# Kernel optimization log

Hardware: AMD Instinct MI355X
Metric: run time of the kernel (lower is better)

## Reference

```python
"""Hybrid diffusion-backbone trunk over latent tokens with an un-noised context prefix.

Inputs:
  x      (BATCH, SEQ, D_MODEL)      noisy latent tokens (flattened GRID_W-wide grid)
  c      (BATCH, D_MODEL)           per-sample conditioning vector (timestep + pooled cond)
  ctx    (BATCH, CTX_LEN, D_MODEL)  context tokens (prefix, no grid)
  c_ctx  (D_MODEL,)                 learned conditioning vector used for context tokens
  per-layer weights stacked on a leading DEPTH axis, final norm gain.
Output:
  (BATCH, SEQ, D_MODEL) latent stream after DEPTH layers and a final RMSNorm.

Each layer: adaLN-modulated RMSNorm -> single combined input projection feeding four
parallel token mixers (bidirectional RG-LRU, 2-D Fourier, multi-scale pooling, short
gated conv) -> per-branch projection to D_MODEL -> per-channel sigmoid-gated sum ->
output projection -> gated residual; then adaLN-modulated RMSNorm -> squared-ReLU MLP
-> gated residual. Context tokens use the same weights, read only context; the RG-LRU
latent scans start from the final context scan state of the same direction.
"""
import jax, jax.numpy as jnp
from jax import lax

D_MODEL = 1024
BATCH = 32
SEQ = 2048
DEPTH = 2

CTX_LEN = 256
GRID_W = 64

D_LRU = 512
LRU_BLOCKS = 8
LRU_BLOCK = D_LRU // LRU_BLOCKS
LRU_CONV = 4
LRU_CONV_LEFT = 2
LRU_C = 8.0
D_FOURIER = 256
D_POOL = 256
POOL_WINDOWS = (2, 4, 8, 16)
POOL_GROUP = D_POOL // len(POOL_WINDOWS)
D_SCONV = 256
SCONV_WIDTH = 3
SCONV_LEFT = 1
N_BRANCH = 4
D_FF = 4 * D_MODEL
N_MOD = 6
EPS = 1e-6

OFF_LRU_X = 0
OFF_LRU_G = OFF_LRU_X + D_LRU
OFF_FOURIER = OFF_LRU_G + D_LRU
OFF_POOL = OFF_FOURIER + D_FOURIER
OFF_SCONV = OFF_POOL + D_POOL
OFF_GATE = OFF_SCONV + 3 * D_SCONV
N_IN = OFF_GATE + N_BRANCH * D_MODEL


def rmsnorm(x, g):
    xf = x.astype(jnp.float32)
    y = xf * lax.rsqrt(jnp.mean(xf * xf, axis=-1, keepdims=True) + EPS)
    return (y * g.astype(jnp.float32)).astype(x.dtype)


def modulate(u, shift, scale):
    return u * (1.0 + scale) + shift


def depthwise_conv(x, w, left):
    k, ch = w.shape
    return lax.conv_general_dilated(
        x, w[:, None, :].astype(x.dtype), window_strides=(1,),
        padding=[(left, k - 1 - left)],
        dimension_numbers=("NWC", "WIO", "NWC"), feature_group_count=ch)


def rglru_bidir(xa, w_a, b_a, w_x, b_x, lam, h0):
    """Two RG-LRU scans (dir 0 forward, dir 1 backward) with separate parameters.
    xa (B, L, D_LRU); w_a, w_x (2, H, bs, bs); b_a, b_x, lam (2, D_LRU); h0 (2, B, D_LRU).
    Returns h (2, B, L, D_LRU) in each direction's scan order (dir 1 is reversed)."""
    bn, length, _ = xa.shape
    xf = xa.astype(jnp.float32)
    xs = jnp.stack([xf, xf[:, ::-1]], axis=0)
    xh = xs.reshape(2, bn, length, LRU_BLOCKS, LRU_BLOCK)
    r = jax.nn.sigmoid(jnp.einsum('dblhi,dhij->dblhj', xh, w_a.astype(jnp.float32))
                       .reshape(2, bn, length, D_LRU) + b_a.astype(jnp.float32)[:, None, None])
    gi = jax.nn.sigmoid(jnp.einsum('dblhi,dhij->dblhj', xh, w_x.astype(jnp.float32))
                        .reshape(2, bn, length, D_LRU) + b_x.astype(jnp.float32)[:, None, None])
    log_a = -LRU_C * r * jax.nn.softplus(-lam.astype(jnp.float32))[:, None, None]
    a = jnp.exp(log_a)
    b = jnp.sqrt(-jnp.expm1(2.0 * log_a)) * (gi * xs)
    b = b.at[:, :, 0].add(a[:, :, 0] * h0)

    def combine(e1, e2):
        a1, b1 = e1
        a2, b2 = e2
        return a1 * a2, a2 * b1 + b2

    _, h = lax.associative_scan(combine, (a, b), axis=2)
    return h


def fourier_mix(u):
    return jnp.fft.fft2(u.astype(jnp.float32), axes=(1, 2), norm="ortho").real.astype(u.dtype)


def multiscale_pool(u, pool_w, pool_scale):
    length = u.shape[2]
    uf = u.astype(jnp.float32)
    cs = jnp.pad(jnp.cumsum(uf, axis=2), ((0, 0), (0, 0), (1, 0), (0, 0)))
    t = jnp.arange(length)
    outs = []
    for gidx, w in enumerate(POOL_WINDOWS):
        lo = jnp.maximum(t - w // 2, 0)
        hi = jnp.minimum(t + w // 2, length)
        sl = slice(gidx * POOL_GROUP, (gidx + 1) * POOL_GROUP)
        csg = cs[..., sl]
        mean = (jnp.take(csg, hi, axis=2) - jnp.take(csg, lo, axis=2)) / (hi - lo).astype(jnp.float32)[:, None]
        outs.append(mean - uf[..., sl])
    p = jnp.concatenate(outs, axis=-1)
    shp = p.shape
    p = jnp.einsum('bnlgi,gij->bnlgj', p.reshape(shp[:-1] + (len(POOL_WINDOWS), POOL_GROUP)),
                   pool_w.astype(jnp.float32)).reshape(shp)
    return (p * pool_scale.astype(jnp.float32)).astype(u.dtype)


def token_mixer(u, pool_rows, h0, w_in, conv_w, conv_b, w_a, b_a, w_x, b_x, lam,
                pool_w, pool_scale, sconv_w, w_br_lru, w_br_fourier, w_br_pool,
                w_br_sconv, w_out):
    """u (B, L, D_MODEL) normalised+modulated tokens of ONE sequence (context or latent).
    Returns mixer output (B, L, D_MODEL) and final RG-LRU states (2, B, D_LRU)."""
    bn, length, _ = u.shape
    z = u @ w_in
    xa = depthwise_conv(z[..., OFF_LRU_X:OFF_LRU_G], conv_w, LRU_CONV_LEFT) + conv_b
    h = rglru_bidir(xa, w_a, b_a, w_x, b_x, lam, h0)
    h_last = h[:, :, -1]
    y_lru = ((h[0] + h[1][:, ::-1]) * jax.nn.gelu(z[..., OFF_LRU_G:OFF_FOURIER].astype(jnp.float32))).astype(u.dtype)
    y_fourier = fourier_mix(z[..., OFF_FOURIER:OFF_POOL])
    zp = z[..., OFF_POOL:OFF_SCONV].reshape(bn, pool_rows, length // pool_rows, D_POOL)
    y_pool = multiscale_pool(zp, pool_w, pool_scale).reshape(bn, length, D_POOL)
    zs = z[..., OFF_SCONV:OFF_GATE]
    gb, gc, hs = zs[..., :D_SCONV], zs[..., D_SCONV:2 * D_SCONV], zs[..., 2 * D_SCONV:]
    y_sconv = gb * depthwise_conv(gc * hs, sconv_w, SCONV_LEFT)
    gates = jax.nn.sigmoid(z[..., OFF_GATE:].reshape(bn, length, N_BRANCH, D_MODEL))
    merged = (gates[:, :, 0] * (y_lru @ w_br_lru)
              + gates[:, :, 1] * (y_fourier @ w_br_fourier)
              + gates[:, :, 2] * (y_pool @ w_br_pool)
              + gates[:, :, 3] * (y_sconv @ w_br_sconv))
    return merged @ w_out, h_last


def sqrelu_mlp(u, w1, w2):
    return jnp.square(jax.nn.relu(u @ w1)) @ w2


def setup_inputs(seed: int = 0) -> dict:
    key = jax.random.key(seed)
    ks = jax.random.split(key, 32)

    def nrm(k, shape, scale):
        return jax.random.normal(k, shape, jnp.float32) * scale

    u_lam = jax.random.uniform(ks[14], (DEPTH, 2, D_LRU), jnp.float32, 0.9, 0.999)
    a_lam = u_lam ** (1.0 / LRU_C)
    return {
        "x": nrm(ks[0], (BATCH, SEQ, D_MODEL), 1.0),
        "c": nrm(ks[1], (BATCH, D_MODEL), 1.0),
        "ctx": nrm(ks[2], (BATCH, CTX_LEN, D_MODEL), 1.0),
        "c_ctx": nrm(ks[3], (D_MODEL,), 1.0),
        "w_mod": nrm(ks[4], (DEPTH, D_MODEL, N_MOD * D_MODEL), 0.5 * D_MODEL ** -0.5),
        "b_mod": nrm(ks[5], (DEPTH, N_MOD * D_MODEL), 0.02),
        "g_norm1": 1.0 + nrm(ks[6], (DEPTH, D_MODEL), 0.02),
        "g_norm2": 1.0 + nrm(ks[7], (DEPTH, D_MODEL), 0.02),
        "w_in": nrm(ks[8], (DEPTH, D_MODEL, N_IN), D_MODEL ** -0.5),
        "lru_conv_w": nrm(ks[9], (DEPTH, LRU_CONV, D_LRU), LRU_CONV ** -0.5),
        "lru_conv_b": nrm(ks[10], (DEPTH, D_LRU), 0.02),
        "lru_w_a": nrm(ks[11], (DEPTH, 2, LRU_BLOCKS, LRU_BLOCK, LRU_BLOCK), LRU_BLOCK ** -0.5),
        "lru_b_a": nrm(ks[12], (DEPTH, 2, D_LRU), 0.1),
        "lru_w_x": nrm(ks[13], (DEPTH, 2, LRU_BLOCKS, LRU_BLOCK, LRU_BLOCK), LRU_BLOCK ** -0.5),
        "lru_b_x": nrm(ks[15], (DEPTH, 2, D_LRU), 0.1),
        "lru_lam": jnp.log(a_lam) - jnp.log1p(-a_lam),
        "pool_w": nrm(ks[16], (DEPTH, len(POOL_WINDOWS), POOL_GROUP, POOL_GROUP), POOL_GROUP ** -0.5),
        "pool_scale": 1.0 + nrm(ks[17], (DEPTH, D_POOL), 0.1),
        "sconv_w": nrm(ks[18], (DEPTH, SCONV_WIDTH, D_SCONV), SCONV_WIDTH ** -0.5),
        "w_br_lru": nrm(ks[19], (DEPTH, D_LRU, D_MODEL), D_LRU ** -0.5),
        "w_br_fourier": nrm(ks[20], (DEPTH, D_FOURIER, D_MODEL), D_FOURIER ** -0.5),
        "w_br_pool": nrm(ks[21], (DEPTH, D_POOL, D_MODEL), D_POOL ** -0.5),
        "w_br_sconv": nrm(ks[22], (DEPTH, D_SCONV, D_MODEL), D_SCONV ** -0.5),
        "w_out": nrm(ks[23], (DEPTH, D_MODEL, D_MODEL), D_MODEL ** -0.5),
        "w_ff1": nrm(ks[24], (DEPTH, D_MODEL, D_FF), D_MODEL ** -0.5),
        "w_ff2": nrm(ks[25], (DEPTH, D_FF, D_MODEL), D_FF ** -0.5),
        "g_final": 1.0 + nrm(ks[26], (D_MODEL,), 0.02),
    }


def reference(x, c, ctx, c_ctx, w_mod, b_mod, g_norm1, g_norm2, w_in, lru_conv_w, lru_conv_b,
              lru_w_a, lru_b_a, lru_w_x, lru_b_x, lru_lam, pool_w, pool_scale, sconv_w,
              w_br_lru, w_br_fourier, w_br_pool, w_br_sconv, w_out, w_ff1, w_ff2, g_final):
    bn = x.shape[0]
    rows = x.shape[1] // GRID_W
    for l in range(DEPTH):
        mixer_params = (w_in[l], lru_conv_w[l], lru_conv_b[l], lru_w_a[l], lru_b_a[l],
                        lru_w_x[l], lru_b_x[l], lru_lam[l], pool_w[l], pool_scale[l], sconv_w[l],
                        w_br_lru[l], w_br_fourier[l], w_br_pool[l], w_br_sconv[l], w_out[l])
        mod = (jax.nn.silu(c) @ w_mod[l] + b_mod[l]).reshape(bn, N_MOD, 1, D_MODEL)
        mod_c = (jax.nn.silu(c_ctx) @ w_mod[l] + b_mod[l]).reshape(N_MOD, D_MODEL)
        uc = modulate(rmsnorm(ctx, g_norm1[l]), mod_c[0], mod_c[1])
        h_zero = jnp.zeros((2, bn, D_LRU), jnp.float32)
        if l < DEPTH - 1:
            yc, h_ctx = token_mixer(uc, 1, h_zero, *mixer_params)
            ctx = ctx + mod_c[2] * yc
            ctx = ctx + mod_c[5] * sqrelu_mlp(
                modulate(rmsnorm(ctx, g_norm2[l]), mod_c[3], mod_c[4]), w_ff1[l], w_ff2[l])
        else:
            xa_c = depthwise_conv(uc @ w_in[l][:, OFF_LRU_X:OFF_LRU_G], lru_conv_w[l], LRU_CONV_LEFT) + lru_conv_b[l]
            h_ctx = rglru_bidir(xa_c, lru_w_a[l], lru_b_a[l], lru_w_x[l], lru_b_x[l], lru_lam[l], h_zero)[:, :, -1]
        ux = modulate(rmsnorm(x, g_norm1[l]), mod[:, 0], mod[:, 1])
        yx, _ = token_mixer(ux, rows, h_ctx, *mixer_params)
        x = x + mod[:, 2] * yx
        x = x + mod[:, 5] * sqrelu_mlp(
            modulate(rmsnorm(x, g_norm2[l]), mod[:, 3], mod[:, 4]), w_ff1[l], w_ff2[l])
    return rmsnorm(x, g_final)
```

## Files before the change

kernel.hip:

```cpp
#include <hip/hip_runtime.h>
#include <hip/hip_cooperative_groups.h>
#include <cstdio>
#include <cstdint>
namespace cg = cooperative_groups;

#ifndef MK_COOP
#define MK_COOP 1
#endif

#define LAS __attribute__((address_space(3)))
typedef unsigned short bf16_t;
typedef short bf16x8 __attribute__((ext_vector_type(8)));
typedef float f32x4 __attribute__((ext_vector_type(4)));
typedef float f32x2 __attribute__((ext_vector_type(2)));
typedef unsigned u32x4 __attribute__((ext_vector_type(4)));
typedef unsigned u32x2 __attribute__((ext_vector_type(2)));

constexpr int NBATCH = 32, SEQ = 2048, CTXL = 256, DM = 1024, DEPTH = 2, DLRU = 512, NIN = 6400, DFF = 4096;
constexpr int NB = 16, NCH = 2;
constexpr int RL = NB * SEQ, RC = NB * CTXL, RT = RL + RC;
constexpr int ZN = 6144, YN = 1280;
constexpr int Z_LG = 512, Z_POOL = 1024, Z_SC = 1280, Z_GATE = 2048;
constexpr int Y_F = 512, Y_POOL = 768, Y_SC = 1024;
constexpr int NSC = 36;
constexpr size_t MiB = 1u << 20;
constexpr size_t WS_CTL = 0, CTL_ZERO_BYTES = 65536;
constexpr size_t WS_MOD = 1 * MiB, WS_WG = 3 * MiB, WS_SUMA = 4 * MiB, WS_SUMH = 7 * MiB, WS_DFTC = 10 * MiB, WS_DFT = 12 * MiB;
constexpr size_t WS_WIN = 28 * MiB, WS_WF = 52 * MiB, WS_WBR = 54 * MiB, WS_WOUT = 60 * MiB, WS_W1 = 64 * MiB, WS_W2 = 80 * MiB;
constexpr size_t WS_CTXW = 96 * MiB, WS_U = 128 * MiB, WS_MRG = 200 * MiB, WS_PT = 272 * MiB, WS_PTC = 304 * MiB, WS_Y = 336 * MiB, WS_Z = 432 * MiB;
constexpr size_t WS_END = WS_Z + (size_t)RT * ZN * 2;
static_assert(WS_END <= 1024 * MiB, "workspace map");
static_assert(WS_Y + (size_t)RT * YN * 2 <= WS_Z && WS_PTC + (size_t)NB * 256 * 4096 * 2 <= WS_Y && WS_MRG + (size_t)RT * DM * 2 <= WS_PT, "workspace map 2");
constexpr int LDS_BYTES = 147456, RING_BYTES = 131072, QSLOT_OFF = LDS_BYTES - 64;
constexpr int NPHASE = 2 + DEPTH * NCH * 9;

__device__ __forceinline__ float bf_lo(unsigned w) { return __uint_as_float(w << 16); }
__device__ __forceinline__ float bf_hi(unsigned w) { return __uint_as_float(w & 0xffff0000u); }
__device__ __forceinline__ unsigned cvt_pk_bf16(float lo, float hi) { unsigned r; asm volatile("v_cvt_pk_bf16_f32 %0, %1, %2" : "=v"(r) : "v"(lo), "v"(hi)); return r; }
__device__ __forceinline__ float sigm(float x) { return __builtin_amdgcn_rcpf(1.0f + __expf(-x)); }
__device__ __forceinline__ float wave_sum(float v) {
#pragma unroll
    for (int o = 1; o < 64; o <<= 1) v += __shfl_xor(v, o);
    return v;
}
#define LDS_WAIT() asm volatile("s_waitcnt lgkmcnt(0)" ::: "memory")

namespace pg8 {
constexpr int BM = 256, BK = 64, HALF = 128, HTB = HALF * BK * 2, STAGE_BYTES = 8 * HTB, NXCD = 8, WGM = 8;
__host__ __device__ __forceinline__ int lds_byte(int r, int c) { const int st = (r >> 4) * 2 + (c >> 5), rr = r & 15, cc = c & 31, ob = rr * 64 + cc * 2; return st * 1024 + (ob ^ (((ob >> 9) & 1) << 5)); }
__host__ __device__ __forceinline__ void stage_rc(int b, int& R, int& C) { const int st = b / 1024, sb = b % 1024, swz = sb ^ (((sb >> 9) & 1) << 5); R = (st >> 1) * 16 + swz / 64; C = (st & 1) * 32 + (swz % 64) / 2; }
__host__ __device__ __forceinline__ int perm32(int rho) { const int n = rho >> 4, i = rho & 15; return 8 * (i >> 2) + 4 * n + (i & 3); }

struct Unit { const char* a; const char* b; char* dst; const char* x0; const char* x1; int nt, seg, ldc; float scale; };
struct Gemm { int lda, ldb; };

__device__ __forceinline__ bool tile_of(long L, int nM, int nN, int& pm, int& pn) {
    const int nwg = nM * nN; if (L >= nwg) return false;
    int wgid = (int)L; { const int q = nwg / NXCD, r = nwg % NXCD, xcd = wgid % NXCD, off = wgid / NXCD; wgid = (xcd < r ? xcd * (q + 1) : r * (q + 1) + (xcd - r) * q) + off; }
    const int nig = WGM * nN, gid = wgid / nig, fm = gid * WGM, gsz = (nM - fm) < WGM ? (nM - fm) : WGM;
    pm = fm + ((wgid % nig) % gsz); pn = (wgid % nig) / gsz; return true;
}

struct EpiBf {
    static constexpr bool PERM = true;
    int act;
    __device__ __forceinline__ bool operator()(f32x4 (&acc)[2][2][4][2], const Unit& u, int wr, int wc, int fr, int fq) const {
        bf16_t* base = (bf16_t*)u.dst + (size_t)(wr * 64 + fr) * u.ldc + wc * 32 + 8 * fq;
        const float sc = u.scale;
#pragma unroll
        for (int ai = 0; ai < 2; ++ai)
#pragma unroll
            for (int m = 0; m < 4; ++m) { bf16_t* rowp = base + (size_t)(ai * HALF + m * 16) * u.ldc;
#pragma unroll
                for (int bj = 0; bj < 2; ++bj) { f32x4 v0 = acc[ai][bj][m][0], v1 = acc[ai][bj][m][1];
                    if (act == 1) {
#pragma unroll
                        for (int e = 0; e < 4; ++e) { const float a = fmaxf(v0[e], 0.f), b = fmaxf(v1[e], 0.f); v0[e] = a * a; v1[e] = b * b; } }
                    v0 = v0 * sc; v1 = v1 * sc;
                    u32x4 w; w.x = cvt_pk_bf16(v0[0], v0[1]); w.y = cvt_pk_bf16(v0[2], v0[3]); w.z = cvt_pk_bf16(v1[0], v1[1]); w.w = cvt_pk_bf16(v1[2], v1[3]);
                    *(u32x4*)(rowp + bj * HALF) = w; } }
        return true;
    }
};
struct EpiRes {
    static constexpr bool PERM = false;
    __device__ __forceinline__ bool operator()(f32x4 (&acc)[2][2][4][2], const Unit& u, int wr, int wc, int fr, int fq) const {
        const float* gv = (const float*)u.x1 + wc * 32 + 4 * fq;
        f32x4 g[2][2];
#pragma unroll
        for (int bj = 0; bj < 2; ++bj)
#pragma unroll
            for (int n = 0; n < 2; ++n) g[bj][n] = *(const f32x4*)(gv + bj * HALF + n * 16);
        const size_t o0 = (size_t)(wr * 64 + fr) * DM + wc * 32 + 4 * fq;
        const float* bs = (const float*)u.x0 + o0; float* od = (float*)u.dst + o0;
#pragma unroll
        for (int ai = 0; ai < 2; ++ai)
#pragma unroll
            for (int m = 0; m < 4; ++m) { const size_t off = (size_t)(ai * HALF + m * 16) * DM;
#pragma unroll
                for (int bj = 0; bj < 2; ++bj)
#pragma unroll
                    for (int n = 0; n < 2; ++n) { const f32x4 b = *(const f32x4*)(bs + off + bj * HALF + n * 16); *(f32x4*)(od + off + bj * HALF + n * 16) = b + g[bj][n] * acc[ai][bj][m][n]; }
                if (m & 1) asm volatile("" ::: "memory"); }
        return true;
    }
};
struct EpiMerge {
    static constexpr bool PERM = true;
    __device__ __forceinline__ void apply(const bool LAST, f32x4 (&acc)[2][2][4][2], const Unit& u, int wr, int wc, int fr, int fq) const {
        const bf16_t* g0 = (const bf16_t*)u.x0 + (size_t)(wr * 64 + fr) * ZN + wc * 32 + 8 * fq;
        bf16_t* base = (bf16_t*)u.dst + (size_t)(wr * 64 + fr) * DM + wc * 32 + 8 * fq;
        const int gboff = LAST ? 0 : DM;
#pragma unroll
        for (int am = 0; am < 4; ++am) { const int ai = am >> 1, m0 = (am & 1) * 2;
            u32x4 ga[2][2], gb[2][2];
#pragma unroll
            for (int mm = 0; mm < 2; ++mm)
#pragma unroll
                for (int bj = 0; bj < 2; ++bj) { const bf16_t* rp = g0 + (size_t)(ai * HALF + (m0 + mm) * 16) * ZN + bj * HALF; ga[mm][bj] = *(const u32x4*)rp; gb[mm][bj] = *(const u32x4*)(rp + gboff); }
#pragma unroll
            for (int mm = 0; mm < 2; ++mm)
#pragma unroll
                for (int bj = 0; bj < 2; ++bj) { const int m = m0 + mm;
                    f32x4 v0 = acc[ai][bj][m][0], v1 = acc[ai][bj][m][1];
#pragma unroll
                    for (int e = 0; e < 4; ++e) {
                        const unsigned wa = ga[mm][bj][e];
                        const float a0 = fminf(fmaxf(bf_lo(wa), -30.f), 30.f), a1 = fminf(fmaxf(bf_hi(wa), -30.f), 30.f);
                        const unsigned wb = gb[mm][bj][e]; const float b0 = fminf(fmaxf(bf_lo(wb), -30.f), 30.f), b1 = fminf(fmaxf(bf_hi(wb), -30.f), 30.f);
                        const float num0 = LAST ? 1.f : 1.f + __expf(-b0), num1 = LAST ? 1.f : 1.f + __expf(-b1);
                        const float f0 = num0 * __builtin_amdgcn_rcpf(1.f + __expf(-a0)), f1 = num1 * __builtin_amdgcn_rcpf(1.f + __expf(-a1));
                        if (e < 2) { v0[2 * e] *= f0; v0[2 * e + 1] *= f1; } else { v1[2 * (e - 2)] *= f0; v1[2 * (e - 2) + 1] *= f1; }
                    }
                    acc[ai][bj][m][0] = v0; acc[ai][bj][m][1] = v1;
                    if (LAST) { u32x4 w; w.x = cvt_pk_bf16(v0[0], v0[1]); w.y = cvt_pk_bf16(v0[2], v0[3]); w.z = cvt_pk_bf16(v1[0], v1[1]); w.w = cvt_pk_bf16(v1[2], v1[3]);
                        *(u32x4*)(base + (size_t)(ai * HALF + m * 16) * DM + bj * HALF) = w; }
                }
            asm volatile("" ::: "memory");
        }
    }
    __device__ __forceinline__ bool operator()(f32x4 (&acc)[2][2][4][2], const Unit& u, int wr, int wc, int fr, int fq) const {
        const bool last = (u.seg == 3); apply(last, acc, u, wr, wc, fr, fq); return last;
    }
};

template <class Epi, class Sched>
__device__ __forceinline__ void gemm_phase(LAS unsigned char* lds, const Gemm g, const Sched& S, const Epi& E, const int tid) {
    const int wid = __builtin_amdgcn_readfirstlane(tid >> 6), lane = tid & 63, wr = wid >> 2, wc = wid & 3, fr = lane & 15, fq = lane >> 4;
    unsigned voffA[2], voffB[2];
#pragma unroll
    for (int i = 0; i < 2; ++i) { int R, C; stage_rc(tid * 16 + i * 8192, R, C); const int Rb = Epi::PERM ? ((R & ~31) + perm32(R & 31)) : R;
        voffA[i] = (unsigned)(R * g.lda + C) * 2u; voffB[i] = (unsigned)(Rb * g.ldb + C) * 2u; }
    const size_t kstep = (size_t)(BK * 2);
    const size_t hstepA = (size_t)HALF * g.lda * 2, hstepB = (size_t)HALF * g.ldb * 2;
    const unsigned ldsw = (unsigned)wid * 1024u;
    const int aoff = lds_byte(wr * 64 + fr, fq * 8), boff = lds_byte(wc * 32 + fr, fq * 8);
#define PG8_SA(b, h) (((b) * 2 + (h)) * HTB)
#define PG8_SB(b, h) ((4 + (b) * 2 + (h)) * HTB)
#define PG8_STAGE(bufoff, gbase, voff) do { _Pragma("unroll") for (int _i = 0; _i < 2; ++_i) \
        __builtin_amdgcn_global_load_lds((const unsigned*)((const char*)(gbase) + (voff)[_i]), (LAS unsigned*)(lds + (bufoff) + ldsw + _i * 8192), 16, 0, 0); } while (0)
#define PG8_LDA(dst, b, h) do { _Pragma("unroll") for (int m = 0; m < 4; ++m) _Pragma("unroll") for (int k = 0; k < 2; ++k) dst[m][k] = *(const LAS bf16x8*)(lds + PG8_SA(b, h) + aoff + m * 2048 + k * 1024); } while (0)
#define PG8_LDB(dst, b, h) do { _Pragma("unroll") for (int n = 0; n < 2; ++n) _Pragma("unroll") for (int k = 0; k < 2; ++k) dst[n][k] = *(const LAS bf16x8*)(lds + PG8_SB(b, h) + boff + n * 2048 + k * 1024); } while (0)
#define PG8_MMA(ai, bj, At, Bt) do { __builtin_amdgcn_s_setprio(1); _Pragma("unroll") for (int m = 0; m < 4; ++m) _Pragma("unroll") for (int n = 0; n < 2; ++n) _Pragma("unroll") for (int k = 0; k < 2; ++k) \
        acc[ai][bj][m][n] = __builtin_amdgcn_mfma_f32_16x16x32_bf16(Bt[n][k], At[m][k], acc[ai][bj][m][n], 0, 0, 0); __builtin_amdgcn_s_setprio(0); } while (0)
#define PG8_WAIT_V(n) asm volatile("s_waitcnt vmcnt(" #n ")" ::: "memory")
#define PG8_WAIT_L(n) asm volatile("s_waitcnt lgkmcnt(" #n ")" ::: "memory")
#define PG8_BAR __builtin_amdgcn_s_barrier()
#define PG8_SCHED __builtin_amdgcn_sched_barrier(0)
    Unit cur, nxt; int ui = 0;
    if (!S.next(0, cur)) return;
    f32x4 acc[2][2][4][2];
#pragma unroll
    for (int a = 0; a < 2; ++a)
#pragma unroll
        for (int b = 0; b < 2; ++b)
#pragma unroll
            for (int m = 0; m < 4; ++m)
#pragma unroll
                for (int n = 0; n < 2; ++n) acc[a][b][m][n] = (f32x4){0.f, 0.f, 0.f, 0.f};
    bf16x8 At[4][2], B0[2][2], B1[2][2];
    const char* cA = cur.a; const char* cB = cur.b;
    PG8_STAGE(PG8_SB(0, 0), cB, voffB); PG8_STAGE(PG8_SB(0, 1), cB + hstepB, voffB); PG8_STAGE(PG8_SA(0, 0), cA, voffA); PG8_STAGE(PG8_SA(0, 1), cA + hstepA, voffA);
    if (wr == 1) PG8_BAR;
    PG8_WAIT_V(2); PG8_BAR;
    PG8_STAGE(PG8_SB(1, 0), cB + kstep, voffB); PG8_STAGE(PG8_SA(1, 0), cA + kstep, voffA); PG8_STAGE(PG8_SB(1, 1), cB + hstepB + kstep, voffB);
    PG8_WAIT_V(6); PG8_BAR;
    for (;;) {
// ... 199 lines not shown
        bf16_t* WG = (bf16_t*)(ws + WS_WG);
        for (int idx = gt; idx < 2 * 8 * 256 * 64; idx += NGT) { const int i = idx & 63, n = (idx >> 6) & 255, h = (idx >> 14) & 7, l = idx >> 17, d = n >> 7, gate = (n >> 6) & 1, j = n & 63;
            const float v = (gate ? A->in[I_WX] : A->in[I_WA])[((size_t)((l * 2 + d) * 8 + h) * 64 + i) * 64 + j];
            WG[idx] = (bf16_t)(cvt_pk_bf16(v, 0.f) & 0xffffu); }
    }
    {
        for (int idx = gt; idx < 2 * 256 * 1024; idx += NGT) { const int n = idx & 1023, i = (idx >> 10) & 255, l = idx >> 18, g = i >> 6, il = i & 63;
            const float* pw = A->in[I_POOLW] + ((size_t)(l * 4 + g) * 64 + il) * 64; const float* ps = A->in[I_POOLS] + l * 256 + g * 64; const float* wb = A->in[I_BRP] + ((size_t)l * 256 + g * 64) * DM + n;
            float s = 0.f;
            for (int j = 0; j < 64; ++j) s += pw[j] * ps[j] * wb[(size_t)j * DM];
            ((bf16_t*)(ws + WS_WBR))[((size_t)l * DM + n) * YN + Y_POOL + i] = (bf16_t)(cvt_pk_bf16(s, 0.f) & 0xffffu); }
    }
    {
        bf16_t* DF = (bf16_t*)(ws + WS_DFT);
        for (int idx = gt; idx < 2048 * 512; idx += NGT) { const int k = idx >> 9, n8 = (idx & 511) * 8; float v[8];
#pragma unroll
            for (int e = 0; e < 8; ++e) { const int np = n8 + e; if (np < 2048) v[e] = cospif((float)((k * np) & 2047) * (1.f / 1024.f)); else v[e] = -sinpif((float)((k * (np - 2048)) & 2047) * (1.f / 1024.f)); }
            u32x4 o; o.x = cvt_pk_bf16(v[0], v[1]); o.y = cvt_pk_bf16(v[2], v[3]); o.z = cvt_pk_bf16(v[4], v[5]); o.w = cvt_pk_bf16(v[6], v[7]);
            *(u32x4*)(DF + (size_t)k * 4096 + n8) = o; }
        bf16_t* DC = (bf16_t*)(ws + WS_DFTC);
        for (int idx = gt; idx < 256 * 64; idx += NGT) { const int k = idx >> 6, n8 = (idx & 63) * 8; float v[8];
#pragma unroll
            for (int e = 0; e < 8; ++e) { const int np = n8 + e; if (np < 256) v[e] = cospif((float)((k * np) & 255) * (1.f / 128.f)); else v[e] = -sinpif((float)((k * (np - 256)) & 255) * (1.f / 128.f)); }
            u32x4 o; o.x = cvt_pk_bf16(v[0], v[1]); o.y = cvt_pk_bf16(v[2], v[3]); o.z = cvt_pk_bf16(v[4], v[5]); o.w = cvt_pk_bf16(v[6], v[7]);
            *(u32x4*)(DC + (size_t)k * 4096 + n8) = o; }
    }
}

__device__ __forceinline__ void norm_phase(ArgP A, int l, int ch, bool second, int G, const int tid) {
    const int lane = tid & 63, wave = tid >> 6;
    unsigned char* ws = A->ws;
    const int nrows = (second && l == 1) ? RL : RT;
    const float* gn = (second ? A->in[I_G2] : A->in[I_G1]) + l * DM;
    const float* MOD = (const float*)(ws + WS_MOD);
    bf16_t* U = (bf16_t*)(ws + WS_U);
    for (int r = blockIdx.x * 8 + wave; r < nrows; r += G * 8) {
        const float* src; int bidx;
        if (r < RL) { const size_t grow = (size_t)ch * RL + r; src = ((!second && l == 0) ? A->in[I_X] : (const float*)A->out) + grow * DM; bidx = ch * NB + (r >> 11); }
        else { const size_t grow = (size_t)ch * RC + (r - RL); src = ((!second && l == 0) ? A->in[I_CTX] : (const float*)(ws + WS_CTXW)) + grow * DM; bidx = 32; }
        const float* sh = MOD + (size_t)((l * 33 + bidx) * 6 + (second ? 3 : 0)) * DM; const float* sc = sh + DM;
        f32x4 v[4]; float s = 0.f;
#pragma unroll
        for (int j = 0; j < 4; ++j) { v[j] = *(const f32x4*)(src + 4 * (lane + 64 * j)); s += (v[j][0] * v[j][0] + v[j][1] * v[j][1]) + (v[j][2] * v[j][2] + v[j][3] * v[j][3]); }
        const float rstd = 1.0f / sqrtf(wave_sum(s) * (1.f / DM) + 1e-6f);
#pragma unroll
        for (int j = 0; j < 4; ++j) { const int col = 4 * (lane + 64 * j);
            const f32x4 gg = *(const f32x4*)(gn + col), s1 = *(const f32x4*)(sc + col), s0 = *(const f32x4*)(sh + col);
            const f32x4 o = (v[j] * rstd) * gg * (s1 + 1.0f) + s0;
            u32x2 w; w.x = cvt_pk_bf16(o[0], o[1]); w.y = cvt_pk_bf16(o[2], o[3]);
            *(u32x2*)(U + (size_t)r * DM + col) = w; }
    }
}
__device__ __forceinline__ void final_norm(ArgP A, int G, const int tid) {
    const int lane = tid & 63, wave = tid >> 6;
    const float* gn = A->in[I_GF];
    for (int r = blockIdx.x * 8 + wave; r < NBATCH * SEQ; r += G * 8) {
        float* p = A->out + (size_t)r * DM;
        f32x4 v[4]; float s = 0.f;
#pragma unroll
        for (int j = 0; j < 4; ++j) { v[j] = *(const f32x4*)(p + 4 * (lane + 64 * j)); s += (v[j][0] * v[j][0] + v[j][1] * v[j][1]) + (v[j][2] * v[j][2] + v[j][3] * v[j][3]); }
        const float rstd = 1.0f / sqrtf(wave_sum(s) * (1.f / DM) + 1e-6f);
#pragma unroll
        for (int j = 0; j < 4; ++j) { const int col = 4 * (lane + 64 * j); const f32x4 gg = *(const f32x4*)(gn + col); *(f32x4*)(p + col) = (v[j] * rstd) * gg; }
    }
}

__device__ __forceinline__ void unpack8(const u32x4 w, float (&f)[8]) {
#pragma unroll
    for (int e = 0; e < 4; ++e) { f[2 * e] = bf_lo(w[e]); f[2 * e + 1] = bf_hi(w[e]); }
}
__device__ __forceinline__ u32x4 pack8(const float (&f)[8]) { u32x4 o; o.x = cvt_pk_bf16(f[0], f[1]); o.y = cvt_pk_bf16(f[2], f[3]); o.z = cvt_pk_bf16(f[4], f[5]); o.w = cvt_pk_bf16(f[6], f[7]); return o; }

__device__ __forceinline__ void lru_item(ArgP A, int l, int it, bool pass2, LAS unsigned char* lds, const int tid) {
    const int lane = tid & 63, wid = tid >> 6;
    unsigned char* ws = A->ws;
    const int head = it & 7, rest = it >> 3;
    int sc, bl;
    if (!pass2 || l == 0) { sc = rest % NSC; bl = rest / NSC; } else { sc = 4 + (rest & 31); bl = rest >> 5; }
    const bool isctx = sc < 4; const int c = isctx ? sc : sc - 4, Lseq = isctx ? CTXL : SEQ, rowbase = isctx ? RL + bl * CTXL : bl * SEQ, t0 = c * 64;
    const bf16_t* Z = (const bf16_t*)(ws + WS_Z);
    LAS float* xaf = (LAS float*)lds;
    LAS bf16_t* xab = (LAS bf16_t*)(lds + 17408);
    LAS float* hbuf = (LAS float*)(lds + 32768);
    {
        const int t = tid >> 3, i8 = (tid & 7) * 8, tok = t0 + t, Cc = head * 64 + i8;
        float acc[8];
        { const f32x4 b0 = *(const f32x4*)(A->in[I_CONVB] + l * DLRU + Cc), b1 = *(const f32x4*)(A->in[I_CONVB] + l * DLRU + Cc + 4);
#pragma unroll
          for (int e = 0; e < 4; ++e) { acc[e] = b0[e]; acc[4 + e] = b1[e]; } }
#pragma unroll
        for (int k = 0; k < 4; ++k) { const int tt = tok + k - 2;
            if (tt >= 0 && tt < Lseq) { float z[8]; unpack8(*(const u32x4*)(Z + (size_t)(rowbase + tt) * ZN + Cc), z);
                const float* cw = A->in[I_CONVW] + (size_t)(l * 4 + k) * DLRU + Cc; const f32x4 c0 = *(const f32x4*)cw, c1 = *(const f32x4*)(cw + 4);
#pragma unroll
                for (int e = 0; e < 4; ++e) { acc[e] += z[e] * c0[e]; acc[4 + e] += z[4 + e] * c1[e]; } } }
        *(LAS f32x4*)(xaf + t * 68 + i8) = (f32x4){acc[0], acc[1], acc[2], acc[3]}; *(LAS f32x4*)(xaf + t * 68 + i8 + 4) = (f32x4){acc[4], acc[5], acc[6], acc[7]};
        *(LAS u32x4*)(xab + t * 72 + i8) = pack8(acc);
    }
    __syncthreads();
    {
        const int d = wid >> 2, g = wid & 3, fr = lane & 15, fq = lane >> 4;
        const bf16_t* wb = (const bf16_t*)(ws + WS_WG) + ((size_t)((l * 8 + head) * 256 + d * 128 + 16 * g + fr)) * 64 + 8 * fq;
        bf16x8 wR[2], wG[2];
#pragma unroll
        for (int ks = 0; ks < 2; ++ks) { wR[ks] = *(const bf16x8*)(wb + 32 * ks); wG[ks] = *(const bf16x8*)(wb + 64 * 64 + 32 * ks); }
        const int cb = head * 64 + 16 * g + 4 * fq;
        const f32x4 ba = *(const f32x4*)(A->in[I_BA] + (l * 2 + d) * DLRU + cb), bxv = *(const f32x4*)(A->in[I_BX] + (l * 2 + d) * DLRU + cb), lam = *(const f32x4*)(A->in[I_LAM] + (l * 2 + d) * DLRU + cb);
        f32x4 sp8;
#pragma unroll
        for (int e = 0; e < 4; ++e) sp8[e] = 8.0f * log1pf(__expf(-lam[e]));
        const int p = (d == 0) ? sc : (isctx ? 3 - c : 4 + 31 - c);
        float* SA = (float*)(ws + WS_SUMA) + ((size_t)(bl * 2 + d) * NSC) * DLRU + cb; float* SH = (float*)(ws + WS_SUMH) + ((size_t)(bl * 2 + d) * NSC) * DLRU + cb;
        f32x4 hin = (f32x4){0.f, 0.f, 0.f, 0.f}, Atot = (f32x4){1.f, 1.f, 1.f, 1.f}, Htot = (f32x4){0.f, 0.f, 0.f, 0.f};
        if (pass2) for (int pp = 0; pp < p; ++pp) { const f32x4 a4 = *(const f32x4*)(SA + (size_t)pp * DLRU), h4 = *(const f32x4*)(SH + (size_t)pp * DLRU); hin = a4 * hin + h4; }
        const int lastl = (lane & 48) | (d ? 0 : 15);
#pragma unroll
        for (int q = 0; q < 4; ++q) { const int tt = d ? 3 - q : q;
            f32x4 aR = (f32x4){0.f, 0.f, 0.f, 0.f}, aG = (f32x4){0.f, 0.f, 0.f, 0.f};
#pragma unroll
            for (int ks = 0; ks < 2; ++ks) { const bf16x8 bfrag = *(const LAS bf16x8*)(xab + (16 * tt + fr) * 72 + 8 * fq + 32 * ks);
                aR = __builtin_amdgcn_mfma_f32_16x16x32_bf16(wR[ks], bfrag, aR, 0, 0, 0); aG = __builtin_amdgcn_mfma_f32_16x16x32_bf16(wG[ks], bfrag, aG, 0, 0, 0); }
            const f32x4 xv = *(const LAS f32x4*)(xaf + (16 * tt + fr) * 68 + 16 * g + 4 * fq);
            f32x4 hv;
#pragma unroll
            for (int e = 0; e < 4; ++e) {
                const float r = sigm(aR[e] + ba[e]), gi = sigm(aG[e] + bxv[e]);
                const float la = -r * sp8[e], a = __expf(la), x2 = -2.0f * la;
                const float om = x2 < 0.1f ? x2 * (1.0f - x2 * (0.5f - x2 * (0.16666667f - x2 * 0.041666668f))) : 1.0f - a * a;
                float Av = a, Bv = sqrtf(om) * gi * xv[e];
#pragma unroll
                for (int off = 1; off < 16; off <<= 1) { const int src = d ? lane + off : lane - off; const float Ap = __shfl(Av, src), Bp = __shfl(Bv, src);
                    const bool valid = d ? (fr + off < 16) : (fr >= off); if (valid) { Bv = Av * Bp + Bv; Av = Av * Ap; } }
                if (pass2) { const float h = Av * hin[e] + Bv; hv[e] = h; hin[e] = __shfl(h, lastl); }
                else { const float AT = __shfl(Av, lastl), BT = __shfl(Bv, lastl); Htot[e] = AT * Htot[e] + BT; Atot[e] = Atot[e] * AT; }
            }
            if (pass2) *(LAS f32x4*)(hbuf + ((d * 64 + 16 * tt + fr) * 68 + 16 * g + 4 * fq)) = hv;
        }
        if (!pass2 && fr == 0) { *(f32x4*)(SA + (size_t)p * DLRU) = Atot; *(f32x4*)(SH + (size_t)p * DLRU) = Htot; }
    }
    if (pass2) {
        __syncthreads();
        const int t = tid >> 3, i8 = (tid & 7) * 8, tok = t0 + t, Cc = head * 64 + i8;
        float zg[8]; unpack8(*(const u32x4*)(Z + (size_t)(rowbase + tok) * ZN + Z_LG + Cc), zg);
        const f32x4 h00 = *(const LAS f32x4*)(hbuf + t * 68 + i8), h01 = *(const LAS f32x4*)(hbuf + t * 68 + i8 + 4), h10 = *(const LAS f32x4*)(hbuf + (64 + t) * 68 + i8), h11 = *(const LAS f32x4*)(hbuf + (64 + t) * 68 + i8 + 4);
        float y[8];
#pragma unroll
        for (int e = 0; e < 8; ++e) { const float hs = e < 4 ? h00[e & 3] + h10[e & 3] : h01[e & 3] + h11[e & 3]; const float x = zg[e];
            const float u2 = 1.5957691216057308f * (x + 0.044715f * x * x * x);
            y[e] = hs * x * sigm(u2); }
        *(u32x4*)((bf16_t*)(ws + WS_Y) + (size_t)(rowbase + tok) * YN + Cc) = pack8(y);
    }
}

__device__ __forceinline__ void seg_decode(int it, int& rowbase, int& s0, int& lob, int& hib, int& Lseq) {
    if (it < 512) { const int bl = it >> 5, sg = it & 31; rowbase = bl * SEQ; s0 = sg * 64; lob = s0; hib = s0 + 64; Lseq = SEQ; }
    else { const int j = it - 512, bl = j >> 2, q = j & 3; rowbase = RL + bl * CTXL; s0 = q * 64; lob = 0; hib = CTXL; Lseq = CTXL; }
}
__device__ __forceinline__ void pool_item(ArgP A, int it, LAS unsigned char* lds, const int tid) {
    unsigned char* ws = A->ws;
    int rowbase, s0, lob, hib, Lseq; seg_decode(it, rowbase, s0, lob, hib, Lseq);
    const bf16_t* Z = (const bf16_t*)(ws + WS_Z);
    LAS float* tile = (LAS float*)lds;
    { const int rr = tid >> 5, c8 = (tid & 31) * 8;
#pragma unroll
      for (int ps = 0; ps < 5; ++ps) { const int jr = ps * 16 + rr, tok = s0 - 8 + jr;
          if (tok >= lob && tok < hib) { float z[8]; unpack8(*(const u32x4*)(Z + (size_t)(rowbase + tok) * ZN + Z_POOL + c8), z);
              *(LAS f32x4*)(tile + jr * 256 + c8) = (f32x4){z[0], z[1], z[2], z[3]}; *(LAS f32x4*)(tile + jr * 256 + c8 + 4) = (f32x4){z[4], z[5], z[6], z[7]}; } } }
    __syncthreads();
    const int chn = tid & 255, half = tid >> 8, w2 = 1 << (chn >> 6);
    bf16_t* Y = (bf16_t*)(ws + WS_Y);
    for (int t = half * 32; t < half * 32 + 32; ++t) { const int tok = s0 + t; const int lo = max(tok - w2, lob), hi = min(tok + w2, hib);
        float s = 0.f; for (int j = lo; j < hi; ++j) s += tile[(j - s0 + 8) * 256 + chn];
        const float pv = s / (float)(hi - lo) - tile[(t + 8) * 256 + chn];
        Y[(size_t)(rowbase + tok) * YN + Y_POOL + chn] = (bf16_t)(cvt_pk_bf16(pv, 0.f) & 0xffffu); }
}
__device__ __forceinline__ void sconv_item(ArgP A, int l, int it, const int tid) {
    unsigned char* ws = A->ws;
    int rowbase, s0, lob, hib, Lseq; seg_decode(it, rowbase, s0, lob, hib, Lseq);
    const bf16_t* Z = (const bf16_t*)(ws + WS_Z);
    const int c8 = (tid & 31) * 8, tr = tid >> 5;
    const float* sw = A->in[I_SCW] + (size_t)l * 3 * 256 + c8;
#pragma unroll
    for (int ps = 0; ps < 4; ++ps) { const int tok = s0 + ps * 16 + tr; float acc[8];
#pragma unroll
        for (int e = 0; e < 8; ++e) acc[e] = 0.f;
#pragma unroll
        for (int dt = -1; dt <= 1; ++dt) { const int tt = tok + dt;
            if (tt >= 0 && tt < Lseq) { float gc[8], hs[8]; const bf16_t* zr = Z + (size_t)(rowbase + tt) * ZN + Z_SC + c8; unpack8(*(const u32x4*)(zr + 256), gc); unpack8(*(const u32x4*)(zr + 512), hs);
                const f32x4 w0 = *(const f32x4*)(sw + (dt + 1) * 256), w1 = *(const f32x4*)(sw + (dt + 1) * 256 + 4);
#pragma unroll
                for (int e = 0; e < 4; ++e) { acc[e] += gc[e] * hs[e] * w0[e]; acc[4 + e] += gc[4 + e] * hs[4 + e] * w1[e]; } } }
        float gb[8]; unpack8(*(const u32x4*)(Z + (size_t)(rowbase + tok) * ZN + Z_SC + c8), gb);
#pragma unroll
        for (int e = 0; e < 8; ++e) acc[e] *= gb[e];
        *(u32x4*)((bf16_t*)(ws + WS_Y) + (size_t)(rowbase + tok) * YN + Y_SC + c8) = pack8(acc); }
}

__device__ __forceinline__ int fetch_item(unsigned* ctr, LAS unsigned char* lds, const int tid) {
    LAS unsigned* slot = (LAS unsigned*)(lds + QSLOT_OFF);
    __syncthreads();
    if (tid == 0) *slot = atomicAdd(ctr, 1u);
    __syncthreads();
    return (int)*slot;
}


#define XB_TMO      128
#define XB_XCNT(j)  (256  + 64 * (j))
#define XB_XSUB(j)  (1280 + 64 * (j))
#define XB_XGEN(j)  (2304 + 64 * (j))
#define XB_TOP      3328
#define XB_TOPGEN   3392
#define XCD_BAR_WORDS 3456
#define XB_SPIN_CAP (1u << 22)
__device__ __forceinline__ unsigned xb_ld(unsigned* p)              { return __hip_atomic_load(p, __ATOMIC_RELAXED, __HIP_MEMORY_SCOPE_AGENT); }
__device__ __forceinline__ unsigned xb_add(unsigned* p, unsigned v) { return __hip_atomic_fetch_add(p, v, __ATOMIC_RELAXED, __HIP_MEMORY_SCOPE_AGENT); }
__device__ __forceinline__ unsigned xb_xcc_id() { return (unsigned)__builtin_amdgcn_s_getreg((3 << 11) | 20) & 0xFu; }
#define XB_SPIN(cond, bar) do { unsigned _sp = 0; while (cond) { __builtin_amdgcn_s_sleep(1); \
    if ((++_sp & 255u) == 0u) { if (xb_ld(&(bar)[XB_TMO])) break; if (_sp > XB_SPIN_CAP) { atomicAdd(&(bar)[XB_TMO], 1u); break; } } } } while (0)
struct XcdBarrier { unsigned* bar; unsigned x; volatile LAS unsigned* st; };
__device__ __forceinline__ XcdBarrier xcd_barrier_post(unsigned* bar, volatile LAS unsigned* st) {
    XcdBarrier b; b.bar = bar; b.x = xb_xcc_id(); b.st = st;
    if (threadIdx.x == 0) (void)xb_add(&bar[XB_XCNT(b.x)], 1u);
    return b;
}
__device__ __forceinline__ void xcd_barrier_complete(unsigned* bar, unsigned x, unsigned& nloc, unsigned& nx) {
    const unsigned G = gridDim.x * gridDim.y * gridDim.z;
    unsigned sum, cnt, mine, sp = 0u;
    for (;;) {
        sum = 0u; cnt = 0u; mine = 0u;
#pragma unroll
        for (unsigned j = 0; j < 16; ++j) { const unsigned c = xb_ld(&bar[XB_XCNT(j)]); sum += c; cnt += (c > 0u) ? 1u : 0u; mine = (j == x) ? c : mine; }
        if (sum == G) break;
        __builtin_amdgcn_s_sleep(1);
        if ((++sp & 255u) == 0u) { if (xb_ld(&bar[XB_TMO])) break; if (sp > XB_SPIN_CAP) { atomicAdd(&bar[XB_TMO], 1u); break; } }
    }
    nloc = mine > 0u ? mine : 1u; nx = cnt > 0u ? cnt : 1u;
}
__device__ __forceinline__ void xcd_barrier(const XcdBarrier& b) {
    asm volatile("s_waitcnt vmcnt(0)" ::: "memory");
    __syncthreads();
    if (threadIdx.x == 0) {
        unsigned* bar = b.bar;
        __builtin_amdgcn_s_waitcnt(0);
        unsigned nloc = b.st[0], nx = b.st[1];
        if (nloc == 0u) { xcd_barrier_complete(bar, b.x, nloc, nx); b.st[0] = nloc; b.st[1] = nx; }
        const unsigned old = xb_add(&bar[XB_XSUB(b.x)], 1u);
        const unsigned gen = old / nloc;
        if (old + 1u == (gen + 1u) * nloc) {
            __builtin_amdgcn_fence(__ATOMIC_RELEASE, "agent");
            asm volatile("s_waitcnt vmcnt(0)" ::: "memory");
            const unsigned og = xb_add(&bar[XB_TOP], 1u);
            const unsigned tg = og / nx;
            if (og + 1u == (tg + 1u) * nx) xb_add(&bar[XB_TOPGEN], 1u);
            else XB_SPIN(xb_ld(&bar[XB_TOPGEN]) == tg, bar);
            __builtin_amdgcn_fence(__ATOMIC_ACQUIRE, "agent");
            xb_add(&bar[XB_XGEN(b.x)], 1u);
            asm volatile("s_waitcnt vmcnt(0)" ::: "memory");
        } else {
            XB_SPIN(xb_ld(&bar[XB_XGEN(b.x)]) == gen, bar);
            __builtin_amdgcn_fence(__ATOMIC_ACQUIRE, "agent");
            asm volatile("s_waitcnt vmcnt(0)" ::: "memory");
        }
    }
    __syncthreads();
}

template <bool COOP>
__global__ void __launch_bounds__(512, 2) fwd_kernel(Args Aparam) {
    extern __shared__ __attribute__((aligned(16))) unsigned char lds_raw[];
    LAS unsigned char* lds = (LAS unsigned char*)lds_raw;
    const int G = gridDim.x;
    ArgP A = (ArgP)__builtin_amdgcn_kernarg_segment_ptr();
    const int ph_lo = A->ph_lo, ph_hi = A->ph_hi;
    XcdBarrier xbar; xbar.bar = nullptr; xbar.x = 0; xbar.st = (volatile LAS unsigned*)(lds + QSLOT_OFF + 16);
    if constexpr (COOP) {
        if (threadIdx.x < 2) xbar.st[threadIdx.x] = 0u;
        __syncthreads();
        xbar = xcd_barrier_post((unsigned*)(A->ws + WS_CTL) + 8192, xbar.st);
    }
    for (int ph = ph_lo; ph < ph_hi; ++ph) {
        asm volatile("" : "+s"(A));
        int tid = threadIdx.x; asm volatile("" : "+v"(tid));
        unsigned* ctl = (unsigned*)(A->ws + WS_CTL);
        if (ph == 0) p0_prologue(A, lds, G, tid);
        else if (ph == NPHASE - 1) final_norm(A, G, tid);
        else {
            const int q = ph - 1, k = q % 9, lc = q / 9, l = lc >> 1, ch = lc & 1;
            if (k == 0 || k == 6) norm_phase(A, l, ch, k == 6, G, tid);
            else if (k == 3) {
                const int total = (l == 0) ? NB * NSC * 8 : NB * 32 * 8;
                for (;;) { const int it = fetch_item(ctl + 64 * ph, lds, tid); if (it >= total) break; lru_item(A, l, it, true, lds, tid); }
            } else {
                Sched S; S.kind = k; S.l = l; S.ch = ch; S.G = G; S.c = (int)blockIdx.x; S.ap = A;
                pg8::Gemm g; g.lda = (k == 2 || k == 8) ? 4096 : (k == 4 ? YN : DM); g.ldb = g.lda;
                if (k == 1 || k == 2 || k == 7) { pg8::EpiBf E; E.act = (k == 7) ? 1 : 0; pg8::gemm_phase<pg8::EpiBf, Sched>(lds, g, S, E, tid); }
                else if (k == 4) { pg8::EpiMerge E; pg8::gemm_phase<pg8::EpiMerge, Sched>(lds, g, S, E, tid); }
                else { pg8::EpiRes E; pg8::gemm_phase<pg8::EpiRes, Sched>(lds, g, S, E, tid); }
                if (k == 2) {
                    const int nseg = (l == 0) ? 576 : 512, n1 = NB * NSC * 8, total = n1 + 2 * nseg;
                    for (;;) { const int it = fetch_item(ctl + 64 * ph, lds, tid); if (it >= total) break;
                        if (it < n1) lru_item(A, l, it, false, lds, tid);
                        else if (it < n1 + nseg) pool_item(A, it - n1, lds, tid);
                        else sconv_item(A, l, it - n1 - nseg, tid); }
                }
            }
        }
        if (ph + 1 < ph_hi) { if constexpr (COOP) { if (ph == 0) cg::this_grid().sync(); else xcd_barrier(xbar); } }
    }
}

extern "C" void kernel_launch(void* const* d_in, const int* in_sizes, int n_in, void* d_out, int out_size, void* d_ws, size_t ws_size, hipStream_t stream) {
    static int grid = 0;
    if (grid == 0) {
        if (n_in != 27 || out_size != NBATCH * SEQ * DM || ws_size < WS_END) { fprintf(stderr, "kernel_launch: unexpected shapes (n_in %d out %d ws %zu)\n", n_in, out_size, ws_size); grid = -1; return; }
        int dev = 0, cus = 0, per_cu = 0;
        hipGetDevice(&dev); hipDeviceGetAttribute(&cus, hipDeviceAttributeMultiprocessorCount, dev);
        hipFuncSetAttribute((const void*)fwd_kernel<true>, hipFuncAttributeMaxDynamicSharedMemorySize, LDS_BYTES);
        hipFuncSetAttribute((const void*)fwd_kernel<false>, hipFuncAttributeMaxDynamicSharedMemorySize, LDS_BYTES);
        hipOccupancyMaxActiveBlocksPerMultiprocessor(&per_cu, (const void*)fwd_kernel<true>, 512, LDS_BYTES);
        (void)hipGetLastError();
        if (per_cu < 1) per_cu = 1;
        grid = cus * 1;
        if (grid <= 0) grid = 256;
    }
    if (grid < 0) return;
    hipMemsetAsync((char*)d_ws + WS_CTL, 0, CTL_ZERO_BYTES, stream);
    Args a{};
    for (int i = 0; i < 27; ++i) a.in[i] = (const float*)d_in[i];
    a.out = (float*)d_out; a.ws = (unsigned char*)d_ws;
#if MK_COOP
    a.ph_lo = 0; a.ph_hi = NPHASE;
    void* args[] = {&a};
    hipError_t e = hipLaunchCooperativeKernel((const void*)fwd_kernel<true>, dim3(grid), dim3(512), args, LDS_BYTES, stream);
    if (e != hipSuccess) fprintf(stderr, "cooperative launch failed: %s (grid %d)\n", hipGetErrorString(e), grid);
#else
    for (int ph = 0; ph < NPHASE; ++ph) { a.ph_lo = ph; a.ph_hi = ph + 1; hipLaunchKernelGGL(fwd_kernel<false>, dim3(grid), dim3(512), LDS_BYTES, stream, a); }
#endif
}
```

Before: 8.674 ms.

## Replace two-pass chunked RG-LRU scan with per-block sequential sweep

Replaces the two-pass chunked RG-LRU (chunk summaries followed by a separate fix-up phase with a grid barrier) with a single sequential sweep per (batch, head) block. Each sweep walks all context and latent chunks in order, carries the hidden state across chunks, prefetches the next chunk's inputs, and writes forward/backward states to new fp32 workspace buffers before a gated combine. The sweeps run on half the grid while the other blocks take pool/sconv items from the work queue. This removes one phase barrier and the summary/fix-up pass, at the cost of long serial per-block work, only 128 sweep items, extra fp32 state traffic and a possible load imbalance.

```diff
diff --git a/kernel.hip b/kernel.hip
--- a/kernel.hip
+++ b/kernel.hip
@@ -7,6 +7,7 @@
 #ifndef MK_COOP
 #define MK_COOP 1
 #endif
+#define PROBE_K -1
 
 #define LAS __attribute__((address_space(3)))
 typedef unsigned short bf16_t;
@@ -28,11 +29,13 @@
 constexpr size_t WS_MOD = 1 * MiB, WS_WG = 3 * MiB, WS_SUMA = 4 * MiB, WS_SUMH = 7 * MiB, WS_DFTC = 10 * MiB, WS_DFT = 12 * MiB;
 constexpr size_t WS_WIN = 28 * MiB, WS_WF = 52 * MiB, WS_WBR = 54 * MiB, WS_WOUT = 60 * MiB, WS_W1 = 64 * MiB, WS_W2 = 80 * MiB;
 constexpr size_t WS_CTXW = 96 * MiB, WS_U = 128 * MiB, WS_MRG = 200 * MiB, WS_PT = 272 * MiB, WS_PTC = 304 * MiB, WS_Y = 336 * MiB, WS_Z = 432 * MiB;
-constexpr size_t WS_END = WS_Z + (size_t)RT * ZN * 2;
+constexpr size_t WS_HF = WS_Z + (size_t)RT * ZN * 2, WS_HB = WS_HF + (size_t)RT * DLRU * 4;
+constexpr size_t WS_END = WS_HB + (size_t)RT * DLRU * 4;
 static_assert(WS_END <= 1024 * MiB, "workspace map");
 static_assert(WS_Y + (size_t)RT * YN * 2 <= WS_Z && WS_PTC + (size_t)NB * 256 * 4096 * 2 <= WS_Y && WS_MRG + (size_t)RT * DM * 2 <= WS_PT, "workspace map 2");
 constexpr int LDS_BYTES = 147456, RING_BYTES = 131072, QSLOT_OFF = LDS_BYTES - 64;
-constexpr int NPHASE = 2 + DEPTH * NCH * 9;
+constexpr int PH_PER = 8 + ((PROBE_K >= 0 && PROBE_K <= 8) ? 1 : 0), PH_BASE = (PROBE_K == 9) ? 2 : 1;
+constexpr int NPHASE = PH_BASE + 1 + DEPTH * NCH * PH_PER;
 
 __device__ __forceinline__ float bf_lo(unsigned w) { return __uint_as_float(w << 16); }
 __device__ __forceinline__ float bf_hi(unsigned w) { return __uint_as_float(w & 0xffff0000u); }
@@ -538,6 +541,120 @@
     }
 }
 
+__device__ __forceinline__ void sweep_chunk(int d, int j, int bl, int& rowbase, int& t0, int& Lseq, bool& isctx) {
+    isctx = j < 4; const int c = isctx ? (d ? 3 - j : j) : (d ? 35 - j : j - 4);
+    Lseq = isctx ? CTXL : SEQ; rowbase = isctx ? RL + bl * CTXL : bl * SEQ; t0 = c * 64;
+}
+__device__ __forceinline__ void lru_sweep(ArgP A, int l, int item, LAS unsigned char* lds, const int tid) {
+    unsigned char* ws = A->ws;
+    const int lane = tid & 63, wid = tid >> 6, d = wid >> 2, g = wid & 3, fr = lane & 15, fq = lane >> 4, hl = tid & 255;
+    const int head = item & 7, bl = item >> 3;
+    const bf16_t* Z = (const bf16_t*)(ws + WS_Z);
+    LAS float* cwl = (LAS float*)(lds + 106496);
+    __syncthreads();
+    if (tid < 256) cwl[tid] = A->in[I_CONVW][(size_t)(l * 4 + (tid >> 6)) * DLRU + head * 64 + (tid & 63)];
+    else if (tid < 320) cwl[tid] = A->in[I_CONVB][l * DLRU + head * 64 + (tid - 256)];
+    const bf16_t* wb = (const bf16_t*)(ws + WS_WG) + ((size_t)((l * 8 + head) * 256 + d * 128 + 16 * g + fr)) * 64 + 8 * fq;
+    bf16x8 wR[2], wG[2];
+#pragma unroll
+    for (int ks = 0; ks < 2; ++ks) { wR[ks] = *(const bf16x8*)(wb + 32 * ks); wG[ks] = *(const bf16x8*)(wb + 64 * 64 + 32 * ks); }
+    const int cb = head * 64 + 16 * g + 4 * fq;
+    const f32x4 ba = *(const f32x4*)(A->in[I_BA] + (l * 2 + d) * DLRU + cb), bxv = *(const f32x4*)(A->in[I_BX] + (l * 2 + d) * DLRU + cb), lam = *(const f32x4*)(A->in[I_LAM] + (l * 2 + d) * DLRU + cb);
+    f32x4 sp8;
+#pragma unroll
+    for (int e = 0; e < 4; ++e) sp8[e] = 8.0f * log1pf(__expf(-lam[e]));
+    float* HX = (float*)(ws + (d ? WS_HB : WS_HF));
+    const int lastl = (lane & 48) | (d ? 0 : 15);
+    const int ct = hl >> 2, ci = (hl & 3) * 16;
+    f32x4 hin = (f32x4){0.f, 0.f, 0.f, 0.f};
+    u32x4 zc[4][2];
+    { int rowbase, t0, Lseq; bool isctx; sweep_chunk(d, 0, bl, rowbase, t0, Lseq, isctx);
+#pragma unroll
+      for (int k = 0; k < 4; ++k) { const int tt = t0 + ct + k - 2; zc[k][0] = (u32x4){0u, 0u, 0u, 0u}; zc[k][1] = (u32x4){0u, 0u, 0u, 0u};
+          if (tt >= 0 && tt < Lseq) { const bf16_t* zr = Z + (size_t)(rowbase + tt) * ZN + head * 64 + ci; zc[k][0] = *(const u32x4*)zr; zc[k][1] = *(const u32x4*)(zr + 8); } } }
+    __syncthreads();
+    for (int j = 0; j < NSC; ++j) {
+        int rowbase, t0, Lseq; bool isctx; sweep_chunk(d, j, bl, rowbase, t0, Lseq, isctx);
+        u32x4 zn[4][2];
+#pragma unroll
+        for (int k = 0; k < 4; ++k) { zn[k][0] = (u32x4){0u, 0u, 0u, 0u}; zn[k][1] = (u32x4){0u, 0u, 0u, 0u}; }
+        if (j + 1 < NSC) { int rb2, t02, Ls2; bool ic2; sweep_chunk(d, j + 1, bl, rb2, t02, Ls2, ic2);
+#pragma unroll
+            for (int k = 0; k < 4; ++k) { const int tt = t02 + ct + k - 2;
+                if (tt >= 0 && tt < Ls2) { const bf16_t* zr = Z + (size_t)(rb2 + tt) * ZN + head * 64 + ci; zn[k][0] = *(const u32x4*)zr; zn[k][1] = *(const u32x4*)(zr + 8); } } }
+        LAS float* xaf = (LAS float*)(lds + d * 53248 + (j & 1) * 26624);
+        LAS bf16_t* xab = (LAS bf16_t*)(lds + d * 53248 + (j & 1) * 26624 + 17408);
+        {
+            float acc[16];
+#pragma unroll
+            for (int q4 = 0; q4 < 4; ++q4) { const f32x4 b = *(const LAS f32x4*)(cwl + 256 + ci + 4 * q4);
+#pragma unroll
+                for (int e = 0; e < 4; ++e) acc[4 * q4 + e] = b[e]; }
+#pragma unroll
+            for (int k = 0; k < 4; ++k) { float z[16]; { float t8[8]; unpack8(zc[k][0], t8);
+#pragma unroll
+                    for (int e = 0; e < 8; ++e) z[e] = t8[e]; unpack8(zc[k][1], t8);
+#pragma unroll
+                    for (int e = 0; e < 8; ++e) z[8 + e] = t8[e]; }
+#pragma unroll
+                for (int q4 = 0; q4 < 4; ++q4) { const f32x4 w = *(const LAS f32x4*)(cwl + k * 64 + ci + 4 * q4);
+#pragma unroll
+                    for (int e = 0; e < 4; ++e) acc[4 * q4 + e] += z[4 * q4 + e] * w[e]; } }
+#pragma unroll
+            for (int q4 = 0; q4 < 4; ++q4) *(LAS f32x4*)(xaf + ct * 68 + ci + 4 * q4) = (f32x4){acc[4 * q4], acc[4 * q4 + 1], acc[4 * q4 + 2], acc[4 * q4 + 3]};
+            { float t8[8];
+#pragma unroll
+              for (int e = 0; e < 8; ++e) t8[e] = acc[e];
+              *(LAS u32x4*)(xab + ct * 72 + ci) = pack8(t8);
+#pragma unroll
+              for (int e = 0; e < 8; ++e) t8[e] = acc[8 + e];
+              *(LAS u32x4*)(xab + ct * 72 + ci + 8) = pack8(t8); }
+        }
+        __syncthreads();
+        const bool wr_h = !(l == 1 && isctx);
+#pragma unroll
+        for (int q = 0; q < 4; ++q) { const int tt = d ? 3 - q : q;
+            f32x4 aR = (f32x4){0.f, 0.f, 0.f, 0.f}, aG = (f32x4){0.f, 0.f, 0.f, 0.f};
+#pragma unroll
+            for (int ks = 0; ks < 2; ++ks) { const bf16x8 bfrag = *(const LAS bf16x8*)(xab + (16 * tt + fr) * 72 + 8 * fq + 32 * ks);
+                aR = __builtin_amdgcn_mfma_f32_16x16x32_bf16(wR[ks], bfrag, aR, 0, 0, 0); aG = __builtin_amdgcn_mfma_f32_16x16x32_bf16(wG[ks], bfrag, aG, 0, 0, 0); }
+            const f32x4 xv = *(const LAS f32x4*)(xaf + (16 * tt + fr) * 68 + 16 * g + 4 * fq);
+            f32x4 hv;
+#pragma unroll
+            for (int e = 0; e < 4; ++e) {
+                const float r = sigm(aR[e] + ba[e]), gi = sigm(aG[e] + bxv[e]);
+                const float la = -r * sp8[e], a = __expf(la), x2 = -2.0f * la;
+                const float om = x2 < 0.1f ? x2 * (1.0f - x2 * (0.5f - x2 * (0.16666667f - x2 * 0.041666668f))) : 1.0f - a * a;
+                float Av = a, Bv = sqrtf(om) * gi * xv[e];
+#pragma unroll
+                for (int off = 1; off < 16; off <<= 1) { const int src = d ? lane + off : lane - off; const float Ap = __shfl(Av, src), Bp = __shfl(Bv, src);
+                    const bool valid = d ? (fr + off < 16) : (fr >= off); if (valid) { Bv = Av * Bp + Bv; Av = Av * Ap; } }
+                const float h = Av * hin[e] + Bv; hv[e] = h; hin[e] = __shfl(h, lastl);
+            }
+            if (wr_h) *(f32x4*)(HX + (size_t)(rowbase + t0 + 16 * tt + fr) * DLRU + cb) = hv;
+        }
+#pragma unroll
+        for (int k = 0; k < 4; ++k) { zc[k][0] = zn[k][0]; zc[k][1] = zn[k][1]; }
+    }
+    asm volatile("s_waitcnt vmcnt(0)" ::: "memory");
+    __syncthreads();
+    {
+        const float* HF = (const float*)(ws + WS_HF); const float* HB = (const float*)(ws + WS_HB);
+        const int t = tid >> 3, i8 = (tid & 7) * 8, Cc = head * 64 + i8;
+        for (int sc = (l == 0 ? 0 : 4); sc < NSC; ++sc) {
+            const int row = (sc < 4 ? RL + bl * CTXL + sc * 64 : bl * SEQ + (sc - 4) * 64) + t;
+            float zg[8]; unpack8(*(const u32x4*)(Z + (size_t)row * ZN + Z_LG + Cc), zg);
+            const f32x4 f0 = *(const f32x4*)(HF + (size_t)row * DLRU + Cc), f1 = *(const f32x4*)(HF + (size_t)row * DLRU + Cc + 4), b0 = *(const f32x4*)(HB + (size_t)row * DLRU + Cc), b1 = *(const f32x4*)(HB + (size_t)row * DLRU + Cc + 4);
+            float y[8];
+#pragma unroll
+            for (int e = 0; e < 8; ++e) { const float hs = e < 4 ? f0[e & 3] + b0[e & 3] : f1[e & 3] + b1[e & 3]; const float x = zg[e];
+                const float u2 = 1.5957691216057308f * (x + 0.044715f * x * x * x);
+                y[e] = hs * x * sigm(u2); }
+            *(u32x4*)((bf16_t*)(ws + WS_Y) + (size_t)row * YN + Cc) = pack8(y);
+        }
+    }
+}
+
 __device__ __forceinline__ void seg_decode(int it, int& rowbase, int& s0, int& lob, int& hib, int& Lseq) {
     if (it < 512) { const int bl = it >> 5, sg = it & 31; rowbase = bl * SEQ; s0 = sg * 64; lob = s0; hib = s0 + 64; Lseq = SEQ; }
     else { const int j = it - 512, bl = j >> 2, q = j & 3; rowbase = RL + bl * CTXL; s0 = q * 64; lob = 0; hib = CTXL; Lseq = CTXL; }
@@ -669,26 +786,26 @@
         asm volatile("" : "+s"(A));
         int tid = threadIdx.x; asm volatile("" : "+v"(tid));
         unsigned* ctl = (unsigned*)(A->ws + WS_CTL);
-        if (ph == 0) p0_prologue(A, lds, G, tid);
+        if (ph < PH_BASE) p0_prologue(A, lds, G, tid);
         else if (ph == NPHASE - 1) final_norm(A, G, tid);
         else {
-            const int q = ph - 1, k = q % 9, lc = q / 9, l = lc >> 1, ch = lc & 1;
+            const int q = ph - PH_BASE, kj = q % PH_PER, lc = q / PH_PER, l = lc >> 1, ch = lc & 1;
+            const int PKJ = PROBE_K < 3 ? PROBE_K : PROBE_K - 1;
+            const int kq = (PROBE_K >= 0 && PROBE_K <= 8 && kj > PKJ) ? kj - 1 : kj;
+            const int k = kq < 3 ? kq : kq + 1;
             if (k == 0 || k == 6) norm_phase(A, l, ch, k == 6, G, tid);
-            else if (k == 3) {
-                const int total = (l == 0) ? NB * NSC * 8 : NB * 32 * 8;
-                for (;;) { const int it = fetch_item(ctl + 64 * ph, lds, tid); if (it >= total) break; lru_item(A, l, it, true, lds, tid); }
-            } else {
+            else {
                 Sched S; S.kind = k; S.l = l; S.ch = ch; S.G = G; S.c = (int)blockIdx.x; S.ap = A;
                 pg8::Gemm g; g.lda = (k == 2 || k == 8) ? 4096 : (k == 4 ? YN : DM); g.ldb = g.lda;
                 if (k == 1 || k == 2 || k == 7) { pg8::EpiBf E; E.act = (k == 7) ? 1 : 0; pg8::gemm_phase<pg8::EpiBf, Sched>(lds, g, S, E, tid); }
                 else if (k == 4) { pg8::EpiMerge E; pg8::gemm_phase<pg8::EpiMerge, Sched>(lds, g, S, E, tid); }
                 else { pg8::EpiRes E; pg8::gemm_phase<pg8::EpiRes, Sched>(lds, g, S, E, tid); }
                 if (k == 2) {
-                    const int nseg = (l == 0) ? 576 : 512, n1 = NB * NSC * 8, total = n1 + 2 * nseg;
+                    for (int it = (int)blockIdx.x - (G >> 1); it >= 0 && it < NB * 8; it += G - (G >> 1)) lru_sweep(A, l, it, lds, tid);
+                    const int nseg = (l == 0) ? 576 : 512, total = 2 * nseg;
                     for (;;) { const int it = fetch_item(ctl + 64 * ph, lds, tid); if (it >= total) break;
-                        if (it < n1) lru_item(A, l, it, false, lds, tid);
-                        else if (it < n1 + nseg) pool_item(A, it - n1, lds, tid);
-                        else sconv_item(A, l, it - n1 - nseg, tid); }
+                        if (it < nseg) pool_item(A, it, lds, tid);
+                        else sconv_item(A, l, it - nseg, tid); }
                 }
             }
         }
```

Result: faster. 7.662 ms (-11.7%).
